# Optimization experiments

Hardware: AMD Instinct MI355X
Metric: run time of the kernel (lower is better)

Reference implementation:

```python
import math
import jax, jax.numpy as jnp
from jax import lax
import numpy as np

D_MODEL = 1024
BATCH = 4
SEQ = 4096
DEPTH = 4

N_MIXERS = 4
EPS = 1e-6
NEG = -1e30
BIG = 1e30
T5_BUCKETS = 32
T5_MAX_DIST = 128
ATTN_HEADS = 16
HEAD_DIM = D_MODEL // ATTN_HEADS
KV_HEADS = 4
GQA = ATTN_HEADS // KV_HEADS
Q_BLOCK = 128
SWA_WINDOW = 128
RWKV_HEAD = 64
RWKV_HEADS = D_MODEL // RWKV_HEAD
RWKV_LORA_W = 64
RWKV_LORA_A = 64
RWKV_GN_EPS = 64e-5
NSA_CMP_LEN = 32
NSA_CMP_STRIDE = 16
NSA_CMP_HIDDEN = 128
NSA_SEL_LEN = 64
NSA_TOPK = 16
NSA_WINDOW = 512
NSA_SEL_QCHUNK = 64
LRU_WIDTH = 1280
LRU_BLOCKS = 16
LRU_BLOCK = LRU_WIDTH // LRU_BLOCKS
LRU_C = 8.0
CONV_WIDTH = 4


def _layers_of(m):
    return len(range(m, DEPTH, N_MIXERS))


def rms_norm(x, g):
    xf = x.astype(jnp.float32)
    y = xf * lax.rsqrt(jnp.mean(xf * xf, axis=-1, keepdims=True) + EPS)
    return (y * g.astype(jnp.float32)).astype(x.dtype)


def t5_bucket(dist):
    max_exact = T5_BUCKETS // 2
    d = jnp.maximum(dist, 0)
    df = jnp.maximum(d, 1).astype(jnp.float32)
    large = max_exact + (jnp.log(df / max_exact) / math.log(T5_MAX_DIST / max_exact)
                         * (T5_BUCKETS - max_exact)).astype(jnp.int32)
    large = jnp.minimum(large, T5_BUCKETS - 1)
    return jnp.where(d < max_exact, d, large)


def q_heads(t, B, T):
    return t.reshape(B, T, KV_HEADS, GQA, HEAD_DIM).transpose(0, 2, 3, 1, 4)


def kv_heads(t, B, T):
    return t.reshape(B, T, KV_HEADS, HEAD_DIM).transpose(0, 2, 1, 3)


def merge_heads(o, B, T):
    return o.transpose(0, 3, 1, 2, 4).reshape(B, T, ATTN_HEADS * HEAD_DIM)


def banded_attention(q, k, v, t5_table, window, sinks=None):
    B, G, R, T, Dh = q.shape
    nb = T // Q_BLOCK
    nprev = -(-window // Q_BLOCK)
    kc = (nprev + 1) * Q_BLOCK
    qb = q.reshape(B, G, R, nb, Q_BLOCK, Dh)
    pad = ((0, 0), (0, 0), (nprev * Q_BLOCK, 0), (0, 0))
    kp = jnp.pad(k, pad).reshape(B, G, nb + nprev, Q_BLOCK, Dh)
    vp = jnp.pad(v, pad).reshape(B, G, nb + nprev, Q_BLOCK, Dh)
    kb = jnp.concatenate([kp[:, :, j:j + nb] for j in range(nprev + 1)], axis=3)
    vb = jnp.concatenate([vp[:, :, j:j + nb] for j in range(nprev + 1)], axis=3)
    s = jnp.einsum('bgrnqd,bgnkd->bgrnqk', qb, kb,
                   preferred_element_type=jnp.float32) * (Dh ** -0.5)
    dist = nprev * Q_BLOCK + jnp.arange(Q_BLOCK)[:, None] - jnp.arange(kc)[None, :]
    kpos = (jnp.arange(nb)[:, None, None] - nprev) * Q_BLOCK + jnp.arange(kc)[None, None, :]
    valid = (dist >= 0) & (dist < window) & (kpos >= 0)
    bias = jnp.take(t5_table, t5_bucket(dist), axis=0)
    bias = jnp.moveaxis(bias, -1, 0).reshape(G, R, Q_BLOCK, kc).astype(jnp.float32)
    s = jnp.where(valid, s + bias[None, :, :, None], NEG)
    if sinks is None:
        p = jax.nn.softmax(s, axis=-1)
    else:
        sk = jnp.broadcast_to(sinks.astype(jnp.float32).reshape(1, G, R, 1, 1, 1), s.shape[:-1] + (1,))
        p = jax.nn.softmax(jnp.concatenate([s, sk], axis=-1), axis=-1)[..., :-1]
    o = jnp.einsum('bgrnqk,bgnkd->bgrnqd', p.astype(v.dtype), vb)
    return o.reshape(B, G, R, T, Dh)


def swa_sink_mixer(xn, w_in, sinks, w_out, t5_table):
    B, T, _ = xn.shape
    nq, nkv = ATTN_HEADS * HEAD_DIM, KV_HEADS * HEAD_DIM
    q, k, v, z = jnp.split(xn @ w_in, [nq, nq + nkv, nq + 2 * nkv], axis=-1)
    o = banded_attention(q_heads(q, B, T), kv_heads(k, B, T), kv_heads(v, B, T),
                         t5_table, SWA_WINDOW, sinks)
    return (merge_heads(o, B, T) * jax.nn.silu(z)) @ w_out


def rwkv7_mixer(xn, mu, w_in, w0, w1, w2, a0, a1, a2, k_k, k_a, r_k, lnx_w, lnx_b, w_out):
    B, T, D = xn.shape
    H, N = RWKV_HEADS, RWKV_HEAD
    C = H * N
    f32 = jnp.float32
    xx = jnp.pad(xn, ((0, 0), (1, 0), (0, 0)))[:, :-1] - xn
    lerp = xn[None] + xx[None] * mu[:, None, None, :]
    rkvz = jnp.einsum('sbtd,dsc->sbtc', lerp[:4], w_in.reshape(D, 4, C))
    r, k, v, z = rkvz[0], rkvz[1], rkvz[2], rkvz[3]
    w = -jax.nn.softplus(-(w0 + jnp.tanh(lerp[4] @ w1) @ w2)) - 0.5
    a = jax.nn.sigmoid(a0 + (lerp[5] @ a1) @ a2)
    hs = lambda t: t.astype(f32).reshape(B, T, H, N)
    kk = hs(k * k_k)
    kk = kk / jnp.maximum(jnp.sqrt(jnp.sum(kk * kk, axis=-1, keepdims=True)), 1e-12)
    k = hs(k * (1 + (a - 1) * k_a))
    r, v, a = hs(r), hs(v), hs(a)
    decay = jnp.exp(-jnp.exp(hs(w)))
    aa, bb = -kk, kk * a

    def step(S, inp):
        r_t, w_t, k_t, v_t, a_t, b_t = inp
        sa = jnp.einsum('bhij,bhj->bhi', S, a_t)
        S = S * w_t[:, :, None, :] + sa[..., None] * b_t[:, :, None, :] + v_t[..., None] * k_t[:, :, None, :]
        return S, jnp.einsum('bhij,bhj->bhi', S, r_t)

    xs = tuple(jnp.moveaxis(t, 1, 0) for t in (r, decay, k, v, aa, bb))
    _, y = lax.scan(step, jnp.zeros((B, H, N, N), f32), xs)
    y = jnp.moveaxis(y, 0, 1)
    mean = jnp.mean(y, axis=-1, keepdims=True)
    var = jnp.mean(jnp.square(y - mean), axis=-1, keepdims=True)
    y = ((y - mean) * lax.rsqrt(var + RWKV_GN_EPS)).reshape(B, T, C) * lnx_w.astype(f32) + lnx_b.astype(f32)
    bonus = jnp.sum(r * k * r_k.astype(f32), axis=-1, keepdims=True) * v
    y = (y + bonus.reshape(B, T, C)) * jax.nn.silu(z.astype(f32))
    return y.astype(xn.dtype) @ w_out


def nsa_mixer(xn, w_in, cmp_pos_k, cmp_k_w1, cmp_k_w2, cmp_pos_v, cmp_v_w1, cmp_v_w2, w_out, t5_table):
    B, T, _ = xn.shape
    G, R, Dh = KV_HEADS, GQA, HEAD_DIM
    f32 = jnp.float32
    nq, nkv = ATTN_HEADS * Dh, G * Dh
    splits = np.cumsum([nq] + [nkv] * 6 + [3 * ATTN_HEADS]).tolist()
    q, kc, vc, ks, vs, kw, vw, gates, z = jnp.split(xn @ w_in, splits, axis=-1)
    q = q_heads(q, B, T)
    kc, vc, ks, vs, kw, vw = (kv_heads(t, B, T) for t in (kc, vc, ks, vs, kw, vw))
    scale = Dh ** -0.5
    tpos = jnp.arange(T)

    n_cmp = (T - NSA_CMP_LEN) // NSA_CMP_STRIDE + 1
    tok_idx = np.arange(n_cmp)[:, None] * NSA_CMP_STRIDE + np.arange(NSA_CMP_LEN)[None, :]

    def compress(t, pos, w1, w2):
        blk = (t[:, :, tok_idx] + pos).reshape(B, G, n_cmp, NSA_CMP_LEN * Dh)
        return jax.nn.silu(blk @ w1) @ w2

    k_cmp = compress(kc, cmp_pos_k, cmp_k_w1, cmp_k_w2)
    v_cmp = compress(vc, cmp_pos_v, cmp_v_w1, cmp_v_w2)
    cmp_start = jnp.arange(n_cmp) * NSA_CMP_STRIDE
    cmp_end = cmp_start + NSA_CMP_LEN - 1
    cmp_ok = cmp_end[None, :] <= tpos[:, None]
    s_c = jnp.einsum('bgrtd,bgnd->bgrtn', q, k_cmp, preferred_element_type=f32) * scale
    p_c = jax.nn.softmax(jnp.where(cmp_ok, s_c, NEG), axis=-1) * cmp_ok
    o_cmp = jnp.einsum('bgrtn,bgnd->bgrtd', p_c.astype(v_cmp.dtype), v_cmp)

    n_sel = T // NSA_SEL_LEN
    k_top = min(NSA_TOPK, n_sel)
    sel_start = jnp.arange(n_sel) * NSA_SEL_LEN
    overlap = ((cmp_start[:, None] < sel_start[None, :] + NSA_SEL_LEN)
               & (cmp_end[:, None] >= sel_start[None, :])).astype(f32)
    imp = jnp.einsum('bgrtn,ns->bgts', p_c, overlap)
    blk = jnp.arange(n_sel)[None, :]
    cur = (tpos // NSA_SEL_LEN)[:, None]
    forced = (blk == 0) | (blk == cur) | (blk == cur - 1)
    future = sel_start[None, :] > tpos[:, None]
    imp = jnp.where(forced, BIG, jnp.where(future, NEG, imp))
    _, sel_idx = lax.top_k(imp, k_top)

    ks_blk = ks.reshape(B, G, n_sel, NSA_SEL_LEN, Dh)
    vs_blk = vs.reshape(B, G, n_sel, NSA_SEL_LEN, Dh)
    QC = NSA_SEL_QCHUNK
    nch = T // QC
    q_ch = jnp.moveaxis(q.reshape(B, G, R, nch, QC, Dh), 3, 0)
    idx_ch = jnp.moveaxis(sel_idx.reshape(B, G, nch, QC, k_top), 2, 0)
    pos_ch = tpos.reshape(nch, QC)
    bi = jnp.arange(B)[:, None, None, None]
    gi = jnp.arange(G)[None, :, None, None]
    gi5 = jnp.arange(G)[None, :, None, None, None]
    table_g = t5_table.reshape(T5_BUCKETS, G, R)

    def sel_chunk(args):
        qc, ic, pc = args
        kg = ks_blk[bi, gi, ic]
        vg = vs_blk[bi, gi, ic]
        kpos = ic[..., None] * NSA_SEL_LEN + jnp.arange(NSA_SEL_LEN)
        dist = pc[None, None, :, None, None] - kpos
        s = jnp.einsum('bgrqd,bgqskd->bgrqsk', qc, kg, preferred_element_type=f32) * scale
        bias = jnp.moveaxis(table_g[t5_bucket(dist), gi5], -1, 2).astype(f32)
        s = jnp.where((dist >= 0)[:, :, None], s + bias, NEG)
        p = jax.nn.softmax(s.reshape(B, G, R, QC, k_top * NSA_SEL_LEN), axis=-1)
        p = p.reshape(B, G, R, QC, k_top, NSA_SEL_LEN)
        return jnp.einsum('bgrqsk,bgqskd->bgrqd', p.astype(vg.dtype), vg)

    o_sel = lax.map(sel_chunk, (q_ch, idx_ch, pos_ch))
    o_sel = jnp.moveaxis(o_sel, 0, 3).reshape(B, G, R, T, Dh)

    o_win = banded_attention(q, kw, vw, t5_table, NSA_WINDOW)

    g = jax.nn.sigmoid(gates).reshape(B, T, 3, G, R).transpose(2, 0, 3, 4, 1)[..., None]
    o = g[0] * o_cmp + g[1] * o_sel + g[2] * o_win
    return (merge_heads(o, B, T) * jax.nn.silu(z)) @ w_out


def rglru_mixer(xn, w_in, conv_w, conv_b, gate_a_w, gate_a_b, gate_x_w, gate_x_b, lam, w_out):
    B, T, _ = xn.shape
    f32 = jnp.float32
    u, z = jnp.split(xn @ w_in, 2, axis=-1)
    u = lax.conv_general_dilated(u, conv_w[:, None, :], window_strides=(1,),
                                 padding=[(CONV_WIDTH - 1, 0)],
                                 dimension_numbers=('NWC', 'WIO', 'NWC'),
                                 feature_group_count=LRU_WIDTH) + conv_b
    ub = u.reshape(B, T, LRU_BLOCKS, LRU_BLOCK)
    r = jax.nn.sigmoid(jnp.einsum('btnc,ncd->btnd', ub, gate_a_w).reshape(B, T, LRU_WIDTH) + gate_a_b)
    i = jax.nn.sigmoid(jnp.einsum('btnc,ncd->btnd', ub, gate_x_w).reshape(B, T, LRU_WIDTH) + gate_x_b)
    log_a = -LRU_C * r.astype(f32) * jax.nn.softplus(-lam.astype(f32))
    a = jnp.exp(log_a)
    b = jnp.sqrt(-jnp.expm1(2.0 * log_a)) * (i * u).astype(f32)

    def combine(left, right):
        a1, b1 = left
        a2, b2 = right
        return a1 * a2, a2 * b1 + b2

    _, h = lax.associative_scan(combine, (a, b), axis=1)
    return (h.astype(xn.dtype) * jax.nn.silu(z)) @ w_out


def setup_inputs(seed: int = 0) -> dict:
    key = jax.random.key(seed)
# ... rest of the reference not shown
```

## Files before the change

### kernel.hip

```cpp
#ifndef CPU_SHIM
#include <hip/hip_runtime.h>
#include <hip/hip_cooperative_groups.h>
#include <cstdio>
#define HD __host__ __device__ __forceinline__
#else
#include <cmath>
#include <cstring>
#include <cstdio>
#include <cstdlib>
#include <cstdint>
#define HD inline
typedef void* hipStream_t;
#endif
#include <cstddef>

#ifndef CFG_B
#define CFG_B 4
#endif
#ifndef CFG_T
#define CFG_T 4096
#endif

namespace cfg {
constexpr int B = CFG_B, T = CFG_T, M = B * T, D = 1024;
// ... 1378 lines not shown
            *(u32x2*)(img) = (u32x2){pack2bf(va[0], va[1]), pack2bf(va[2], va[3])}; *(u32x2*)(img + 2048) = (u32x2){pack2bf(vr[0], vr[1]), pack2bf(vr[2], vr[3])};
            *(u32x2*)(img + 4096) = (u32x2){pack2bf(bt[0], bt[1]), pack2bf(bt[2], bt[3])}; *(u32x2*)(img + 6144) = (u32x2){pack2bf(vk[0], vk[1]), pack2bf(vk[2], vk[3])};
        }
        if (t == 15) *(float4*)(G15 + ch * 64 + j0) = make_float4(gc[0], gc[1], gc[2], gc[3]);
#pragma unroll
        for (int e = 0; e < 4; ++e) {   }
#pragma unroll
        for (int e = 0; e < 4; ++e) clx[e] = vk[e];
    }
    __syncthreads();
    {
        const int wv = __builtin_amdgcn_readfirstlane(tid >> 6), lane = tid & 63, q = lane >> 4, l15 = lane & 15;
        const char* xb_ = (const char*)(mM2 + 16 * 17) + (wv >> 1) * 2048;
        const char* yb_ = (const char*)(mM2 + 16 * 17) + 4096 + (wv & 1) * 2048;
        f32x4 acc = {0.f, 0.f, 0.f, 0.f};
#pragma unroll
        for (int ks = 0; ks < 2; ++ks) {
            const int off = l15 * 128 + (((ks * 4 + q) ^ (l15 & 7)) << 4);
            const bf16x8 xf = *(const bf16x8*)(xb_ + off), yf = *(const bf16x8*)(yb_ + off);
            acc = __builtin_amdgcn_mfma_f32_16x16x32_bf16(xf, yf, acc, 0, 0, 0);
        }
        float* dst = wv == 0 ? mAab : (wv == 1 ? mAak : (wv == 2 ? mArb : mArk));
        const bool strict = wv < 2;
#pragma unroll
        for (int r = 0; r < 4; ++r) { const int tt = 4 * q + r, ss = l15; dst[tt * 17 + ss] = (strict ? ss < tt : ss <= tt) ? acc[r] : 0.f; }
    }
    __syncthreads();
    if (tid < 16) {
        float col[16];
#pragma unroll
        for (int i = 0; i < 16; ++i) {
            float acc = (i == tid) ? 1.0f : 0.f;
#pragma unroll
            for (int jj = 0; jj < i; ++jj) acc += mAab[i * 17 + jj] * col[jj];
            col[i] = acc; mTin[i * 17 + tid] = acc;
        }
    }
    __syncthreads();
    float wv[4] = {0.f, 0.f, 0.f, 0.f}, m2 = 0.f;
#pragma unroll
    for (int s = 0; s < 16; ++s) { const float ti = mTin[t * 17 + s]; const float4 a4 = *(const float4*)(sA + s * 68 + j0); wv[0] += ti * a4.x; wv[1] += ti * a4.y; wv[2] += ti * a4.z; wv[3] += ti * a4.w; m2 += ti * mAak[s * 17 + jq]; }
    *(float4*)(sW + t * 68 + j0) = make_float4(wv[0], wv[1], wv[2], wv[3]); mM2[t * 17 + jq] = m2;
    __syncthreads();
    float rh[4]; { const float4 r4 = *(const float4*)(sR + t * 68 + j0); rh[0] = r4.x; rh[1] = r4.y; rh[2] = r4.z; rh[3] = r4.w; }
    float m3 = mArk[t * 17 + jq];
#pragma unroll
    for (int s = 0; s < 16; ++s) { const float ar = mArb[t * 17 + s]; const float4 w4 = *(const float4*)(sW + s * 68 + j0); rh[0] += ar * w4.x; rh[1] += ar * w4.y; rh[2] += ar * w4.z; rh[3] += ar * w4.w; m3 += ar * mM2[s * 17 + jq]; }
    *(u32x2*)(WL + m * D + h * 64 + j0) = (u32x2){pack2bf(wv[0], wv[1]), pack2bf(wv[2], wv[3])};
    *(u32x2*)(P + m * 4096 + h * 64 + j0) = (u32x2){pack2bf(rh[0], rh[1]), pack2bf(rh[2], rh[3])};
#pragma unroll
    for (int e = 0; e < 4; ++e) { AV[(m0 + jq) * D + h * 64 + e * 16 + t] = f2bf(bt[e]); P[(m0 + jq) * 4096 + 1024 + h * 64 + e * 16 + t] = f2bf(clx[e]); }
    M2g[ch * 256 + t * 16 + jq] = f2bf(m2); M3g[ch * 256 + t * 16 + jq] = f2bf(m3);
    __syncthreads();
}

#define MFMA32(a, b, c) __builtin_amdgcn_mfma_f32_16x16x32_bf16(__builtin_bit_cast(bf16x8, a), __builtin_bit_cast(bf16x8, b), c, 0, 0, 0)
DI void rwkv_chunk_scan(const bf16* __restrict__ P, const bf16* __restrict__ WL, const bf16* __restrict__ AV, const float* __restrict__ G15, const bf16* __restrict__ M2g, const bf16* __restrict__ M3g,
                        bf16* __restrict__ YS, int bh, char* smem) {
    constexpr int SLOT = 12288, YOFF = 49152;
    const int tid = TIDX, lane = tid & 63, vs = __builtin_amdgcn_readfirstlane(tid >> 6), q = lane >> 4, l15 = lane & 15; const int b = bh >> 4, h = bh & 15;
    const size_t mb = (size_t)b * T; const size_t ch0 = (size_t)(b * 16 + h) * RW_NCH;
    const char *s0, *s1, *s2; size_t d0, d1, d2;
    if (tid < 128) { const int c8 = tid >> 4, t = tid & 15; s0 = (const char*)(WL + (mb + t) * D + h * 64 + c8 * 8); d0 = (size_t)16 * D * 2; }
    else { const int pp = tid - 128, c8 = pp >> 4, t = pp & 15; s0 = (const char*)(P + (mb + t) * 4096 + h * 64 + c8 * 8); d0 = (size_t)16 * 4096 * 2; }
    if (tid < 128) { const int r = tid >> 3, c8 = tid & 7; s1 = (const char*)(P + (mb + r) * 4096 + 1024 + h * 64 + c8 * 8); d1 = (size_t)16 * 4096 * 2; }
    else { const int pp = tid - 128, r = pp >> 3, c8 = pp & 7; s1 = (const char*)(AV + (mb + r) * D + h * 64 + c8 * 8); d1 = (size_t)16 * D * 2; }
    if (tid < 128) { const int r = tid >> 3, c8 = tid & 7; s2 = (const char*)(P + (mb + r) * 4096 + 2048 + h * 64 + c8 * 8); d2 = (size_t)16 * 4096 * 2; }
    else if (tid < 160) { s2 = (const char*)(M2g + ch0 * 256 + (tid - 128) * 8); d2 = 512; }
    else if (tid < 192) { s2 = (const char*)(M3g + ch0 * 256 + (tid - 160) * 8); d2 = 512; }
    else { const int pp = tid < 208 ? tid - 192 : 0; s2 = (const char*)(G15 + ch0 * 64 + pp * 4); d2 = 256; }
    const int dma_off = vs * 1024;
#define RW_DMA(c_) { char* dst = smem + ((c_) & 3) * SLOT + dma_off; GLDS16(s0 + (size_t)(c_) * d0, dst); GLDS16(s1 + (size_t)(c_) * d1, dst + 4096); GLDS16(s2 + (size_t)(c_) * d2, dst + 8192); }
#define RW_BARRIER() { asm volatile("s_waitcnt lgkmcnt(0)" ::: "memory"); __builtin_amdgcn_s_barrier(); asm volatile("" ::: "memory"); }
    f32x4 H0 = {0.f, 0.f, 0.f, 0.f}, H1 = H0, H2 = H0, H3 = H0;
    const int oW = (((q >> 1)) * 16 + l15) * 16 + (q & 1) * 8;
    const int oK = 4096 + ((l15 >> 2) * 8 + (l15 & 3) * 2 + (q >> 1)) * 16 + (q & 1) * 8;
    const int oM = 10240 + l15 * 32 + q * 8;
    const int oV = 8192 + (4 * q) * 128 + (vs * 16 + l15) * 2;
    const int oG = 11264 + (4 * q) * 4;
    const int oY = YOFF + ((4 * q) * 64 + vs * 16 + l15) * 2;
    RW_DMA(0); RW_DMA(1); RW_DMA(2);
    asm volatile("s_waitcnt vmcnt(6)" ::: "memory");
    RW_BARRIER();
    for (int c = 0; c < RW_NCH; ++c) {
        if (c + 3 < RW_NCH) RW_DMA(c + 3);
        const char* sl = smem + (c & 3) * SLOT;
        {
            const f32x4 z4 = {0.f, 0.f, 0.f, 0.f};
            const u32x4 Hb0 = {pack2bf(H0[0], H0[1]), pack2bf(H0[2], H0[3]), pack2bf(H1[0], H1[1]), pack2bf(H1[2], H1[3])};
            const u32x4 Hb1 = {pack2bf(H2[0], H2[1]), pack2bf(H2[2], H2[3]), pack2bf(H3[0], H3[1]), pack2bf(H3[2], H3[3])};
            const unsigned v0 = *(const bf16*)(sl + oV), v1 = *(const bf16*)(sl + oV + 128), v2 = *(const bf16*)(sl + oV + 256), v3 = *(const bf16*)(sl + oV + 384);
            const unsigned v01 = v0 | (v1 << 16), v23 = v2 | (v3 << 16);
            const u32x4 Vlo = {v01, v23, 0u, 0u};
            const u32x2 m2 = *(const u32x2*)(sl + oM), m3 = *(const u32x2*)(sl + oM + 512);
            const u32x2 w0 = *(const u32x2*)(sl + oW), w1 = *(const u32x2*)(sl + oW + 512), w2 = *(const u32x2*)(sl + oW + 1024), w3 = *(const u32x2*)(sl + oW + 1536);
            const u32x2 r0 = *(const u32x2*)(sl + 2048 + oW), r1 = *(const u32x2*)(sl + 2048 + oW + 512), r2 = *(const u32x2*)(sl + 2048 + oW + 1024), r3 = *(const u32x2*)(sl + 2048 + oW + 1536);
            f32x4 U = MFMA32(((u32x4){m2[0], m2[1], 0u, 0u}), Vlo, z4);
            U = MFMA32(((u32x4){w0[0], w0[1], w1[0], w1[1]}), Hb0, U); U = MFMA32(((u32x4){w2[0], w2[1], w3[0], w3[1]}), Hb1, U);
            f32x4 Y = MFMA32(((u32x4){m3[0], m3[1], 0u, 0u}), Vlo, z4);
            Y = MFMA32(((u32x4){r0[0], r0[1], r1[0], r1[1]}), Hb0, Y); Y = MFMA32(((u32x4){r2[0], r2[1], r3[0], r3[1]}), Hb1, Y);
            const u32x4 VU = {v01, v23, pack2bf(U[0], U[1]), pack2bf(U[2], U[3])};
            const u32x2 k0 = *(const u32x2*)(sl + oK), k1 = *(const u32x2*)(sl + oK + 512), k2 = *(const u32x2*)(sl + oK + 1024), k3 = *(const u32x2*)(sl + oK + 1536);
            const u32x2 b0 = *(const u32x2*)(sl + 2048 + oK), b1 = *(const u32x2*)(sl + 2048 + oK + 512), b2 = *(const u32x2*)(sl + 2048 + oK + 1024), b3 = *(const u32x2*)(sl + 2048 + oK + 1536);
            const f32x4 g0 = *(const f32x4*)(sl + oG), g1 = *(const f32x4*)(sl + oG + 64), g2 = *(const f32x4*)(sl + oG + 128), g3 = *(const f32x4*)(sl + oG + 192);
            const f32x4 a0 = MFMA32(((u32x4){k0[0], k0[1], b0[0], b0[1]}), VU, H0), a1 = MFMA32(((u32x4){k1[0], k1[1], b1[0], b1[1]}), VU, H1);
            const f32x4 a2 = MFMA32(((u32x4){k2[0], k2[1], b2[0], b2[1]}), VU, H2), a3 = MFMA32(((u32x4){k3[0], k3[1], b3[0], b3[1]}), VU, H3);
            H0 = a0 * g0; H1 = a1 * g1; H2 = a2 * g2; H3 = a3 * g3;
            char* yb = smem + oY + (c & 7) * 2048;
#pragma unroll
            for (int r = 0; r < 4; ++r) *(bf16*)(yb + r * 128) = f2bf(Y[r]);
        }
        const bool flush = (c & 7) == 7;
        if (flush) {
            RW_BARRIER();
            u32x4 yv[4];
#pragma unroll
            for (int k = 0; k < 4; ++k) yv[k] = *(const u32x4*)(smem + YOFF + (tid + 256 * k) * 16);
#pragma unroll
            for (int k = 0; k < 4; ++k) { const int pc = tid + 256 * k, rr = pc >> 3, c8 = pc & 7; *(u32x4*)(YS + (mb + (size_t)(c - 7) * 16 + rr) * D + h * 64 + c8 * 8) = yv[k]; }
            asm volatile("s_waitcnt vmcnt(0)" ::: "memory");
        } else if (c + 3 < RW_NCH) { asm volatile("s_waitcnt vmcnt(6)" ::: "memory"); }
        else if (c + 2 < RW_NCH) { asm volatile("s_waitcnt vmcnt(3)" ::: "memory"); }
        else { asm volatile("s_waitcnt vmcnt(0)" ::: "memory"); }
        RW_BARRIER();
    }
#undef RW_DMA
#undef RW_BARRIER
}
DI void rwkv_gn_rows2(const bf16* __restrict__ P, const float* __restrict__ BON, const float* __restrict__ lnw, const float* __restrict__ lnb, bf16* __restrict__ YS) {
    const int tid = TIDX, lane = tid & 63, wave = tid >> 6; const int c = wave * 256 + lane * 4;
    const float4 lw = *(const float4*)(lnw + c), lb = *(const float4*)(lnb + c);
    for (size_t m = blockIdx.x; m < (size_t)M; m += gridDim.x) {
        const u32x2 yy = *(const u32x2*)(YS + m * D + c), vv = *(const u32x2*)(P + m * 4096 + 2048 + c), zz = *(const u32x2*)(P + m * 4096 + 3072 + c);
        const float bs = BON[m * 16 + (c >> 6)];
        const float y[4] = {bflo(yy[0]), bfhi(yy[0]), bflo(yy[1]), bfhi(yy[1])}, v[4] = {bflo(vv[0]), bfhi(vv[0]), bflo(vv[1]), bfhi(vv[1])}, z[4] = {bflo(zz[0]), bfhi(zz[0]), bflo(zz[1]), bfhi(zz[1])};
        const float lwv[4] = {lw.x, lw.y, lw.z, lw.w}, lbv[4] = {lb.x, lb.y, lb.z, lb.w};
        const float mean = dpp_sum16((y[0] + y[1]) + (y[2] + y[3])) * (1.0f / 64.0f);
        float var = 0.f;
#pragma unroll
        for (int i = 0; i < 4; ++i) { const float d = y[i] - mean; var += d * d; }
        var = dpp_sum16(var) * (1.0f / 64.0f);
        const float rstd = 1.0f / sqrtf(var + 64e-5f);
        float o[4];
#pragma unroll
        for (int i = 0; i < 4; ++i) o[i] = ((y[i] - mean) * rstd * lwv[i] + lbv[i] + bs * v[i]) * siluf_(z[i]);
        *(u32x2*)(YS + m * D + c) = (u32x2){pack2bf(o[0], o[1]), pack2bf(o[2], o[3])};
    }
}

struct FastBufs { char* ws; };

DI void rows_xb_parts(const float* __restrict__ x, bf16* xb, float* parts) {
    const int lane = TIDX & 63, wave = TIDX >> 6;
    for (int m = blockIdx.x * 4 + wave; m < M; m += gridDim.x * 4) {
        const float* xr = x + (size_t)m * D; float s = 0.f;
#pragma unroll
        for (int i = 0; i < 2; ++i) {
            const int k = (i * 64 + lane) * 8; const float4 a = *(const float4*)(xr + k), b = *(const float4*)(xr + k + 4);
            const float w[8] = {a.x, a.y, a.z, a.w, b.x, b.y, b.z, b.w};
#pragma unroll
            for (int j = 0; j < 8; ++j) s += w[j] * w[j];
            store8bf(xb + (size_t)m * D + k, w);
        }
#pragma unroll
        for (int o = 32; o >= 1; o >>= 1) s += __shfl_xor(s, o);
        if (lane < 16) parts[(size_t)m * 16 + lane] = lane == 0 ? s : 0.f;
    }
}
DI void rows_xn(const float* __restrict__ x, const float* parts, const float* __restrict__ g, bf16* xn) {
    const int lane = TIDX & 63, wave = TIDX >> 6;
    for (int m = blockIdx.x * 4 + wave; m < M; m += gridDim.x * 4) {
        const float rs = rstd_from_parts(parts, m); const float* xr = x + (size_t)m * D;
#pragma unroll
        for (int i = 0; i < 2; ++i) {
            const int k = (i * 64 + lane) * 8; const float4 a = *(const float4*)(xr + k), b = *(const float4*)(xr + k + 4);
            const float4 ga = *(const float4*)(g + k), gb = *(const float4*)(g + k + 4);
            const float w[8] = {a.x * rs * ga.x, a.y * rs * ga.y, a.z * rs * ga.z, a.w * rs * ga.w, b.x * rs * gb.x, b.y * rs * gb.y, b.z * rs * gb.z, b.w * rs * gb.w};
            store8bf(xn + (size_t)m * D + k, w);
        }
    }
}
DI void rows_final(float* x, const float* parts, const float* __restrict__ g) {
    const int lane = TIDX & 63, wave = TIDX >> 6;
    for (int m = blockIdx.x * 4 + wave; m < M; m += gridDim.x * 4) {
        const float rs = rstd_from_parts(parts, m); float* xr = x + (size_t)m * D;
#pragma unroll
        for (int i = 0; i < 4; ++i) {
            const int k = (i * 64 + lane) * 4; float4 a = *(float4*)(xr + k); const float4 ga = *(const float4*)(g + k);
            a.x *= rs * ga.x; a.y *= rs * ga.y; a.z *= rs * ga.z; a.w *= rs * ga.w; *(float4*)(xr + k) = a;
        }
    }
}
enum { PH_PREP0 = 0, PH_IN0, PH_ATTN0, PH_OUT0, PH_PREP1, PH_IN1, PH_LORA1, PH_CPREP1, PH_SCAN1, PH_GN1, PH_OUT1, PH_PREP2, PH_IN2, PH_B2, PH_C2, PH_D2, PH_OUT2, PH_PREP3, PH_IN3, PH_GATE3, PH_SCANA3, PH_SCANB3, PH_OUT3, PH_FINAL };

namespace wbo {
constexpr size_t IN = 0;
constexpr size_t OUT = (size_t)4352 * 1024;
constexpr size_t EXTRA = OUT + (size_t)1280 * 1024;
}

template <int PH>
DI void run_phase(const Params& p, char* smem) {
    char* ws = p.ws;
    float* parts = (float*)(ws + fw::PARTS);
    constexpr int LAYER = PH <= PH_OUT0 ? 0 : PH <= PH_OUT1 ? 1 : PH <= PH_OUT2 ? 2 : 3;
    constexpr size_t WBOFF = LAYER == 0 ? 200 * fw::MB : LAYER == 1 ? 238 * fw::MB : LAYER == 2 ? 240 * fw::MB : 1 * fw::MB;
    bf16* WB = (bf16*)(ws + WBOFF);
    bf16* XB = (bf16*)(ws + ((PH == PH_PREP0 || PH == PH_IN0) ? 130 * fw::MB : 174 * fw::MB));
// ... 66 lines not shown
        convert_seg(p.c_v_w2, 64, 0, 64, 128, WB + wbo::EXTRA + (size_t)256 * 2048 + 64 * 128, nullptr, smf, tb);
        if (blockIdx.x < 16) {
            const int which = blockIdx.x >> 3, i = blockIdx.x & 7; const float* pos = which ? p.c_pos_v : p.c_pos_k; const float* w1 = which ? p.c_v_w1 : p.c_k_w1;
            float* b8 = (float*)(ws + 12 * fw::MB);
            if (TIDX < 128) { float a = 0.f; for (int k = i * 256; k < i * 256 + 256; ++k) a += pos[k] * w1[(size_t)k * 128 + TIDX]; b8[(which * 8 + i) * 128 + TIDX] = a; }
        }
    } else if (PH == PH_IN2) {
        gemm_sched(14, 1, [&](bool big, int mt, int nt) {
            if (big) gemm_tile2(ALoadPlain{XB, D}, WB + wbo::IN, 1024, mt * 128, nt * 256, EpiL2{P, (bf16*)(ws + 114 * fw::MB), (bf16*)(ws + 122 * fw::MB), parts}, smem);
            else gemm_tile(ALoadPlain{XB, D}, WB + wbo::IN, 1024, mt * 128, 3584 + nt * 128, EpiL2{P, (bf16*)(ws + 114 * fw::MB), (bf16*)(ws + 122 * fw::MB), parts}, smem);
        });
    } else if (PH == PH_B2) {
        for (int it = blockIdx.x; it < 64; it += gridDim.x) { const int which = it >> 5, rt = it & 31;
            cmp_tile(P, WB + wbo::EXTRA + (size_t)which * 128 * 2048, (const float*)(ws + 12 * fw::MB) + which * 8 * 128, WB + wbo::EXTRA + (size_t)256 * 2048 + which * 64 * 128, which, rt,
                     (bf16*)(ws + 5 * fw::MB), (bf16*)(ws + 6 * fw::MB), smem); }
        build_bias_lut(p.t5, smem, false);
        const int nwin = B * G * (T / (16 * ANQT_WIN));
        const bool split = gridDim.x == 512 && nwin == 2048;
        const int bid = blockIdx.x, nb = bid - 64, cnt = bid < 64 ? 2 : (nb < 128 ? 5 : 4);
        for (int k = 0;; ++k) {
            int item;
            if (split) { if (k >= cnt) break; item = bid < 64 ? k * 512 + 448 + bid : (k < 4 ? k * 512 + nb : (2 + (nb >> 6)) * 512 + 448 + (nb & 63)); }
            else { const int it = (bid < 64 ? bid + (int)gridDim.x : bid) + k * (int)gridDim.x; if (it >= 64 + nwin) break; item = it - 64; }
            win_item(P, (const bf16*)(ws + 122 * fw::MB), (bf16*)(ws + 130 * fw::MB), item, smem);
        }
    } else if (PH == PH_C2) {
        for (int it = blockIdx.x; it < B * G * (T / 32); it += gridDim.x)
            cmpsel_item(P, (const bf16*)(ws + 5 * fw::MB), (const bf16*)(ws + 6 * fw::MB), (bf16*)(ws + 162 * fw::MB), (unsigned long long*)(ws + 9 * fw::MB), it, smem);
    } else if (PH == PH_D2) {
        build_bias_lut(p.t5, smem, false);
        for (int it = blockIdx.x; it < B * G * (T / (16 * ANQT_SEL)); it += gridDim.x)
            sel_item(P, (const bf16*)(ws + 114 * fw::MB), (const unsigned long long*)(ws + 9 * fw::MB), (const bf16*)(ws + 162 * fw::MB), (const bf16*)(ws + 130 * fw::MB), (bf16*)(ws + 206 * fw::MB), it, smem);
    } else if (PH == PH_OUT2) {
        gemm_sched(4, 0, [&](bool, int mt, int nt) { gemm_tile2(ALoadPlain{(const bf16*)(ws + 206 * fw::MB), D}, WB + wbo::OUT, 1024, mt * 128, nt * 256, EpiResid{X, X, XB, parts}, smem); });
    } else if (PH == PH_PREP3) {
        int tb = 0;
        convert_seg(p.d_w_in, 2560, 0, 2560, 1024, WB + wbo::IN, p.norm_g + 3 * D, smf, tb);
        convert_seg(p.d_w_out, 1024, 0, 1024, 1280, WB + wbo::OUT, nullptr, smf, tb);
        lru_convert_gates(p.d_ga_w, p.d_gx_w, WB + wbo::EXTRA);
        for (int i = blockIdx.x * NTHREADS + TIDX; i < LW; i += gridDim.x * NTHREADS) ((float*)(ws + 12 * fw::MB + 786432))[i] = -8.0f * softplusf_(-p.d_lambda[i]);
    } else if (PH == PH_IN3) {
        gemm_sched(8, 4, [&](bool big, int mt, int nt) {
            if (big) gemm_tile2(ALoadPlain{XB, D}, WB + wbo::IN, 1024, mt * 128, nt * 256, EpiBf16{P, 2560, parts}, smem);
            else gemm_tile(ALoadPlain{XB, D}, WB + wbo::IN, 1024, mt * 128, 2048 + nt * 128, EpiBf16{P, 2560, parts}, smem);
        });
    } else if (PH == PH_GATE3) {
        for (int it = blockIdx.x; it < (M / 128) * 16; it += gridDim.x)
            lru_gate_item(P, p.d_conv_w, p.d_conv_b, WB + wbo::EXTRA, p.d_ga_b, p.d_gx_b, (const float*)(ws + 12 * fw::MB + 786432), (bf16*)(ws + wsl::L3_LA), (bf16*)(ws + wsl::L3_BV), (float2*)(ws + wsl::L3_UC), it, smem);
    } else if (PH == PH_SCANB3) {
        for (int it = blockIdx.x; it < B * (T / 64) * 5; it += gridDim.x)
            lru_scan2_item((const bf16*)(ws + wsl::L3_LA), (const bf16*)(ws + wsl::L3_BV), (const float2*)(ws + wsl::L3_UC), P, (bf16*)(ws + wsl::L3_AO), it);
    } else if (PH == PH_OUT3) {
        gemm_sched(4, 0, [&](bool, int mt, int nt) { gemm_tile2(ALoadPlain{(const bf16*)(ws + wsl::L3_AO), LW}, WB + wbo::OUT, 1280, mt * 128, nt * 256, EpiResid{X, X, nullptr, parts}, smem); });
    } else if (PH == PH_FINAL) {
        rows_final(X, parts, p.final_g);
    }
}

template <int PH> __global__ void __launch_bounds__(NTHREADS, 2) k_phase(Params p) {
    extern __shared__ __attribute__((aligned(16))) char smem[];
    run_phase<PH>(p, smem);
}
#define LDS_BYTES 73728
#define MEGA_LDS_BYTES (73728 + 64)
template <int PH> static void launch_phase(const Params& p, hipStream_t s) {
    static bool attr = false;
    if (!attr) { hipFuncSetAttribute((const void*)k_phase<PH>, hipFuncAttributeMaxDynamicSharedMemorySize, LDS_BYTES); attr = true; }
    hipLaunchKernelGGL(k_phase<PH>, dim3(512), dim3(NTHREADS), LDS_BYTES, s, p);
}


#define XB_TMO      128
#define XB_XCNT(j)  (256  + 64 * (j))
#define XB_XSUB(j)  (1280 + 64 * (j))
#define XB_XGEN(j)  (2304 + 64 * (j))
#define XB_TOP      3328
#define XB_TOPGEN   3392
#define XCD_BAR_WORDS 3456
#define XB_SPIN_CAP (1u << 22)
#define LAS __attribute__((address_space(3)))
DI unsigned xb_ld(unsigned* p)              { return __hip_atomic_load(p, __ATOMIC_RELAXED, __HIP_MEMORY_SCOPE_AGENT); }
DI unsigned xb_add(unsigned* p, unsigned v) { return __hip_atomic_fetch_add(p, v, __ATOMIC_RELAXED, __HIP_MEMORY_SCOPE_AGENT); }
DI unsigned xb_xcc_id() { return (unsigned)__builtin_amdgcn_s_getreg((3 << 11) | 20) & 0xFu; }
#define XB_SPIN(cond, bar) do { unsigned _sp = 0; while (cond) { if (_sp < 64u) __builtin_amdgcn_s_sleep(2); else __builtin_amdgcn_s_sleep(8); \
    if ((++_sp & 255u) == 0u) { if (xb_ld(&(bar)[XB_TMO])) break; if (_sp > XB_SPIN_CAP) { atomicAdd(&(bar)[XB_TMO], 1u); break; } } } } while (0)
struct XcdBarrier { unsigned* bar; unsigned x; volatile LAS unsigned* st; };
DI XcdBarrier xcd_barrier_post(unsigned* bar, volatile LAS unsigned* st) {
    XcdBarrier b; b.bar = bar; b.x = xb_xcc_id(); b.st = st;
    if (threadIdx.x == 0) (void)xb_add(&bar[XB_XCNT(b.x)], 1u);
    return b;
}
DI void xcd_barrier_complete(unsigned* bar, unsigned x, unsigned& nloc, unsigned& nx) {
    const unsigned G = gridDim.x * gridDim.y * gridDim.z;
    unsigned sum, cnt, mine, sp = 0u;
    for (;;) {
        sum = 0u; cnt = 0u; mine = 0u;
#pragma unroll
        for (unsigned j = 0; j < 16; ++j) { const unsigned c = xb_ld(&bar[XB_XCNT(j)]); sum += c; cnt += (c > 0u) ? 1u : 0u; mine = (j == x) ? c : mine; }
        if (sum == G) break;
        __builtin_amdgcn_s_sleep(1);
        if ((++sp & 255u) == 0u) { if (xb_ld(&bar[XB_TMO])) break; if (sp > XB_SPIN_CAP) { atomicAdd(&bar[XB_TMO], 1u); break; } }
    }
    nloc = mine > 0u ? mine : 1u; nx = cnt > 0u ? cnt : 1u;
}
DI void xcd_barrier(const XcdBarrier& b) {
    asm volatile("s_waitcnt vmcnt(0)" ::: "memory");
    __syncthreads();
    if (threadIdx.x == 0) {
        unsigned* bar = b.bar;
        __builtin_amdgcn_s_waitcnt(0);
        unsigned nloc = b.st[0], nx = b.st[1];
        if (nloc == 0u) { xcd_barrier_complete(bar, b.x, nloc, nx); b.st[0] = nloc; b.st[1] = nx; }
        const unsigned old = xb_add(&bar[XB_XSUB(b.x)], 1u);
        const unsigned gen = old / nloc;
        asm volatile("buffer_inv sc1" ::: "memory");
        if (old + 1u == (gen + 1u) * nloc) {
            __builtin_amdgcn_fence(__ATOMIC_RELEASE, "agent");
            asm volatile("s_waitcnt vmcnt(0)" ::: "memory");
            const unsigned og = xb_add(&bar[XB_TOP], 1u);
            const unsigned tg = og / nx;
            if (og + 1u == (tg + 1u) * nx) xb_add(&bar[XB_TOPGEN], 1u);
            else XB_SPIN(xb_ld(&bar[XB_TOPGEN]) == tg, bar);
            xb_add(&bar[XB_XGEN(b.x)], 1u);
            asm volatile("s_waitcnt vmcnt(0)" ::: "memory");
        } else {
            XB_SPIN(xb_ld(&bar[XB_XGEN(b.x)]) == gen, bar);
            asm volatile("s_waitcnt vmcnt(0)" ::: "memory");
        }
    }
    __syncthreads();
}

#define MEGA_PHASES(X) X(PH_IN0) X(PH_ATTN0) X(PH_OUT0) X(PH_PREP1) X(PH_IN1) X(PH_LORA1) X(PH_CPREP1) X(PH_SCAN1) X(PH_GN1) X(PH_OUT1) \
    X(PH_PREP2) X(PH_IN2) X(PH_B2) X(PH_C2) X(PH_D2) X(PH_OUT2) X(PH_PREP3) X(PH_IN3) X(PH_GATE3) X(PH_SCANB3) X(PH_OUT3)
__global__ void __launch_bounds__(NTHREADS, 2) mega_kernel(Params p) {
    extern __shared__ __attribute__((aligned(16))) char smem[];
    cooperative_groups::grid_group grid = cooperative_groups::this_grid();
    volatile LAS unsigned* xst = (volatile LAS unsigned*)(smem + 73728);
    if (threadIdx.x < 4) xst[threadIdx.x] = 0u;
    __syncthreads();
    XcdBarrier xb = xcd_barrier_post((unsigned*)p.ws, xst);
    run_phase<PH_PREP0>(p, smem);
    if (p.ws == nullptr) grid.sync();
    xcd_barrier(xb);
#define MEGA_STEP(ph) run_phase<ph>(p, smem); xcd_barrier(xb);
    MEGA_PHASES(MEGA_STEP)
#undef MEGA_STEP
    run_phase<PH_FINAL>(p, smem);
}
static void launch_mega(const Params& p, hipStream_t s) {
    static int grid_blocks = 0;
    if (!grid_blocks) {
        int dev = 0, cus = 0, per_cu = 0;
        hipGetDevice(&dev);
        hipDeviceGetAttribute(&cus, hipDeviceAttributeMultiprocessorCount, dev);
        hipFuncSetAttribute((const void*)mega_kernel, hipFuncAttributeMaxDynamicSharedMemorySize, MEGA_LDS_BYTES);
        hipOccupancyMaxActiveBlocksPerMultiprocessor(&per_cu, mega_kernel, NTHREADS, MEGA_LDS_BYTES);
        if (per_cu > 2) per_cu = 2;
        if (per_cu < 1) per_cu = 1;
        grid_blocks = cus * per_cu;
    }
    hipMemsetAsync(p.ws, 0, 16384, s);
    Params pp = p; void* args[] = {&pp};
    hipError_t e = hipLaunchCooperativeKernel((const void*)mega_kernel, dim3(grid_blocks), dim3(NTHREADS), args, MEGA_LDS_BYTES, s);
    if (e != hipSuccess) fprintf(stderr, "cooperative launch failed: %s (grid %d)\n", hipGetErrorString(e), grid_blocks);
}
#endif
// ... 139 lines not shown
```

Before: 2.142 ms.

## Defer RWKV output MFMAs by one chunk and drop flush store drain

In the RWKV recurrent scan, the Y output MFMAs for chunk c are now computed in iteration c+1 using saved previous-state operands, interleaved with the U MFMAs to break the dependency chain on the critical recurrence path. The Y staging flush is shifted one chunk later and no longer waits for vmcnt(0) after issuing global stores; instead the vmcnt threshold is relaxed for a few iterations after a flush. The spin-barrier backoff sleep is also lengthened. This costs extra registers for the carried operands plus an epilogue, and if the relaxed waitcnt accounting is wrong it risks reading stale LDS slots.

```diff
diff --git a/kernel.hip b/kernel.hip
--- a/kernel.hip
+++ b/kernel.hip
@@ -1484,6 +1484,11 @@
     RW_DMA(0); RW_DMA(1); RW_DMA(2);
     asm volatile("s_waitcnt vmcnt(6)" ::: "memory");
     RW_BARRIER();
+    u32x4 pHb0 = {0u, 0u, 0u, 0u}, pHb1 = pHb0, pVlo = pHb0; u32x2 pm3 = {0u, 0u}, pr0 = pm3, pr1 = pm3, pr2 = pm3, pr3 = pm3;
+    int sincef = 3;
+#define RW_FLUSH(cbase_) { u32x4 yv[4]; \
+        _Pragma("unroll") for (int k = 0; k < 4; ++k) yv[k] = *(const u32x4*)(smem + YOFF + (tid + 256 * k) * 16); \
+        _Pragma("unroll") for (int k = 0; k < 4; ++k) { const int pc = tid + 256 * k, rr = pc >> 3, c8 = pc & 7; *(u32x4*)(YS + (mb + (size_t)(cbase_) * 16 + rr) * D + h * 64 + c8 * 8) = yv[k]; } }
     for (int c = 0; c < RW_NCH; ++c) {
         if (c + 3 < RW_NCH) RW_DMA(c + 3);
         const char* sl = smem + (c & 3) * SLOT;
@@ -1498,9 +1503,11 @@
             const u32x2 w0 = *(const u32x2*)(sl + oW), w1 = *(const u32x2*)(sl + oW + 512), w2 = *(const u32x2*)(sl + oW + 1024), w3 = *(const u32x2*)(sl + oW + 1536);
             const u32x2 r0 = *(const u32x2*)(sl + 2048 + oW), r1 = *(const u32x2*)(sl + 2048 + oW + 512), r2 = *(const u32x2*)(sl + 2048 + oW + 1024), r3 = *(const u32x2*)(sl + 2048 + oW + 1536);
             f32x4 U = MFMA32(((u32x4){m2[0], m2[1], 0u, 0u}), Vlo, z4);
-            U = MFMA32(((u32x4){w0[0], w0[1], w1[0], w1[1]}), Hb0, U); U = MFMA32(((u32x4){w2[0], w2[1], w3[0], w3[1]}), Hb1, U);
-            f32x4 Y = MFMA32(((u32x4){m3[0], m3[1], 0u, 0u}), Vlo, z4);
-            Y = MFMA32(((u32x4){r0[0], r0[1], r1[0], r1[1]}), Hb0, Y); Y = MFMA32(((u32x4){r2[0], r2[1], r3[0], r3[1]}), Hb1, Y);
+            f32x4 Y = MFMA32(((u32x4){pm3[0], pm3[1], 0u, 0u}), pVlo, z4);
+            U = MFMA32(((u32x4){w0[0], w0[1], w1[0], w1[1]}), Hb0, U);
+            Y = MFMA32(((u32x4){pr0[0], pr0[1], pr1[0], pr1[1]}), pHb0, Y);
+            U = MFMA32(((u32x4){w2[0], w2[1], w3[0], w3[1]}), Hb1, U);
+            Y = MFMA32(((u32x4){pr2[0], pr2[1], pr3[0], pr3[1]}), pHb1, Y);
             const u32x4 VU = {v01, v23, pack2bf(U[0], U[1]), pack2bf(U[2], U[3])};
             const u32x2 k0 = *(const u32x2*)(sl + oK), k1 = *(const u32x2*)(sl + oK + 512), k2 = *(const u32x2*)(sl + oK + 1024), k3 = *(const u32x2*)(sl + oK + 1536);
             const u32x2 b0 = *(const u32x2*)(sl + 2048 + oK), b1 = *(const u32x2*)(sl + 2048 + oK + 512), b2 = *(const u32x2*)(sl + 2048 + oK + 1024), b3 = *(const u32x2*)(sl + 2048 + oK + 1536);
@@ -1508,24 +1515,39 @@
             const f32x4 a0 = MFMA32(((u32x4){k0[0], k0[1], b0[0], b0[1]}), VU, H0), a1 = MFMA32(((u32x4){k1[0], k1[1], b1[0], b1[1]}), VU, H1);
             const f32x4 a2 = MFMA32(((u32x4){k2[0], k2[1], b2[0], b2[1]}), VU, H2), a3 = MFMA32(((u32x4){k3[0], k3[1], b3[0], b3[1]}), VU, H3);
             H0 = a0 * g0; H1 = a1 * g1; H2 = a2 * g2; H3 = a3 * g3;
-            char* yb = smem + oY + (c & 7) * 2048;
-#pragma unroll
-            for (int r = 0; r < 4; ++r) *(bf16*)(yb + r * 128) = f2bf(Y[r]);
-        }
-        const bool flush = (c & 7) == 7;
+            if (c > 0) {
+                char* yb = smem + oY + ((c - 1) & 7) * 2048;
+                const unsigned y01 = pack2bf(Y[0], Y[1]), y23 = pack2bf(Y[2], Y[3]);
+                *(unsigned short*)(yb) = (unsigned short)y01; *(unsigned short*)(yb + 128) = (unsigned short)(y01 >> 16);
+                *(unsigned short*)(yb + 256) = (unsigned short)y23; *(unsigned short*)(yb + 384) = (unsigned short)(y23 >> 16);
+            }
+            pHb0 = Hb0; pHb1 = Hb1; pVlo = Vlo; pm3 = m3; pr0 = r0; pr1 = r1; pr2 = r2; pr3 = r3;
+        }
+        const bool flush = c > 0 && (c & 7) == 0;
         if (flush) {
             RW_BARRIER();
-            u32x4 yv[4];
-#pragma unroll
-            for (int k = 0; k < 4; ++k) yv[k] = *(const u32x4*)(smem + YOFF + (tid + 256 * k) * 16);
-#pragma unroll
-            for (int k = 0; k < 4; ++k) { const int pc = tid + 256 * k, rr = pc >> 3, c8 = pc & 7; *(u32x4*)(YS + (mb + (size_t)(c - 7) * 16 + rr) * D + h * 64 + c8 * 8) = yv[k]; }
-            asm volatile("s_waitcnt vmcnt(0)" ::: "memory");
-        } else if (c + 3 < RW_NCH) { asm volatile("s_waitcnt vmcnt(6)" ::: "memory"); }
+            RW_FLUSH(c - 8);
+            sincef = 0;
+        }
+        if (c + 3 < RW_NCH) { if (sincef <= 2) asm volatile("s_waitcnt vmcnt(10)" ::: "memory"); else asm volatile("s_waitcnt vmcnt(6)" ::: "memory"); }
         else if (c + 2 < RW_NCH) { asm volatile("s_waitcnt vmcnt(3)" ::: "memory"); }
         else { asm volatile("s_waitcnt vmcnt(0)" ::: "memory"); }
         RW_BARRIER();
-    }
+        ++sincef;
+    }
+    {
+        const f32x4 z4 = {0.f, 0.f, 0.f, 0.f};
+        f32x4 Y = MFMA32(((u32x4){pm3[0], pm3[1], 0u, 0u}), pVlo, z4);
+        Y = MFMA32(((u32x4){pr0[0], pr0[1], pr1[0], pr1[1]}), pHb0, Y);
+        Y = MFMA32(((u32x4){pr2[0], pr2[1], pr3[0], pr3[1]}), pHb1, Y);
+        char* yb = smem + oY + ((RW_NCH - 1) & 7) * 2048;
+        const unsigned y01 = pack2bf(Y[0], Y[1]), y23 = pack2bf(Y[2], Y[3]);
+        *(unsigned short*)(yb) = (unsigned short)y01; *(unsigned short*)(yb + 128) = (unsigned short)(y01 >> 16);
+        *(unsigned short*)(yb + 256) = (unsigned short)y23; *(unsigned short*)(yb + 384) = (unsigned short)(y23 >> 16);
+        RW_BARRIER();
+        RW_FLUSH(RW_NCH - 8);
+    }
+#undef RW_FLUSH
 #undef RW_DMA
 #undef RW_BARRIER
 }
@@ -1758,7 +1780,7 @@
 DI unsigned xb_ld(unsigned* p)              { return __hip_atomic_load(p, __ATOMIC_RELAXED, __HIP_MEMORY_SCOPE_AGENT); }
 DI unsigned xb_add(unsigned* p, unsigned v) { return __hip_atomic_fetch_add(p, v, __ATOMIC_RELAXED, __HIP_MEMORY_SCOPE_AGENT); }
 DI unsigned xb_xcc_id() { return (unsigned)__builtin_amdgcn_s_getreg((3 << 11) | 20) & 0xFu; }
-#define XB_SPIN(cond, bar) do { unsigned _sp = 0; while (cond) { if (_sp < 64u) __builtin_amdgcn_s_sleep(2); else __builtin_amdgcn_s_sleep(8); \
+#define XB_SPIN(cond, bar) do { unsigned _sp = 0; while (cond) { if (_sp < 64u) __builtin_amdgcn_s_sleep(2); else __builtin_amdgcn_s_sleep(32); \
     if ((++_sp & 255u) == 0u) { if (xb_ld(&(bar)[XB_TMO])) break; if (_sp > XB_SPIN_CAP) { atomicAdd(&(bar)[XB_TMO], 1u); break; } } } } while (0)
 struct XcdBarrier { unsigned* bar; unsigned x; volatile LAS unsigned* st; };
 DI XcdBarrier xcd_barrier_post(unsigned* bar, volatile LAS unsigned* st) {
```

Result: no change. 2.119 ms (-1.1%).
